# Optimization experiments

Measured on AMD Instinct MI355X. Metric: run time of the kernel, lower is better.

Reference implementation:

```python
import jax, jax.numpy as jnp
from jax import lax

D_MODEL = 1024
BATCH = 2
SEQ = 8192
DEPTH = 2

GRID_W = 64
CTX_LEN = 256
N_EVEN = (DEPTH + 1) // 2
N_ODD = DEPTH // 2
N_MOD = 6
EPS = 1e-6
NEG = -1e30
D_LRU = D_MODEL // 2
LRU_HEADS = 8
LRU_HEAD_DIM = D_LRU // LRU_HEADS
LRU_C = 8.0
CONV_A_W = 4
D_SC = D_MODEL // 2
CONV_B_W = 3
RC_IN_WIDTH = 2 * D_LRU + 3 * D_SC
HEAD_DIM = 64
N_Q_HEADS = D_MODEL // HEAD_DIM
N_KV_HEADS = 4
GQA_GROUP = N_Q_HEADS // N_KV_HEADS
D_Q = N_Q_HEADS * HEAD_DIM
D_KV = N_KV_HEADS * HEAD_DIM
WINDOW = 128
BLOCK = 128
ROPE_BASE = 10000.0
ROPE_FREQS = HEAD_DIM // 4
D_FF = -(-8 * D_MODEL // (3 * 256)) * 256


def rmsnorm(x, g):
    x32 = x.astype(jnp.float32)
    y = x32 * lax.rsqrt(jnp.mean(x32 * x32, axis=-1, keepdims=True) + EPS)
    return (y * g.astype(jnp.float32)).astype(x.dtype)


def modulate(h, shift, scale):
    return h * (1 + scale) + shift


def swiglu(h, w_in, w_out):
    g, u = jnp.split(h @ w_in, 2, axis=-1)
    return (jax.nn.silu(g) * u) @ w_out


def depthwise_conv(x, w, pad):
    return lax.conv_general_dilated(
        x, w[:, None, :], window_strides=(1,), padding=[pad],
        dimension_numbers=('NWC', 'WIO', 'NWC'), feature_group_count=x.shape[-1])


def block_diag(x, w, b):
    B_, T, _ = x.shape
    xh = x.reshape(B_, T, LRU_HEADS, LRU_HEAD_DIM)
    return (jnp.einsum('bthi,hij->bthj', xh, w) + b).reshape(B_, T, D_LRU)


def rglru_coeffs(xc, r_w, r_b, i_w, i_b, lam):
    r = jax.nn.sigmoid(block_diag(xc, r_w, r_b).astype(jnp.float32))
    ig = jax.nn.sigmoid(block_diag(xc, i_w, i_b).astype(jnp.float32))
    log_a = -LRU_C * r * jax.nn.softplus(-lam.astype(jnp.float32))
    a = jnp.exp(log_a)
    mult = jnp.sqrt(jnp.maximum(-jnp.expm1(2.0 * log_a), 1e-12))
    return a, mult * ig * xc.astype(jnp.float32)


def _lin_combine(left, right):
    a_l, b_l = left
    a_r, b_r = right
    return a_r * a_l, a_r * b_l + b_r


def linear_scan(a, b, h0):
    a_cum, b_cum = lax.associative_scan(_lin_combine, (a, b), axis=1)
    h = a_cum * h0[:, None, :] + b_cum
    return h, h[:, -1]


def bidir_rglru(xc_c, xc_l, r_w, r_b, i_w, i_b, lam):
    outs_c, outs_l = [], []
    for d in range(2):
        ac, bc = rglru_coeffs(xc_c, r_w[d], r_b[d], i_w[d], i_b[d], lam[d])
        al, bl = rglru_coeffs(xc_l, r_w[d], r_b[d], i_w[d], i_b[d], lam[d])
        if d == 1:
            ac, bc, al, bl = (jnp.flip(t, axis=1) for t in (ac, bc, al, bl))
        hc, hc_last = linear_scan(ac, bc, jnp.zeros_like(ac[:, 0]))
        hl, _ = linear_scan(al, bl, hc_last)
        if d == 1:
            hc, hl = jnp.flip(hc, axis=1), jnp.flip(hl, axis=1)
        outs_c.append(hc)
        outs_l.append(hl)
    return outs_c[0] + outs_c[1], outs_l[0] + outs_l[1]


def rc_mixer(hc, hl, w_in, conv_a_w, conv_a_b, r_w, r_b, i_w, i_b, lam, conv_b_w, w_out, ctx_out):
    splits = [D_LRU, 2 * D_LRU, 2 * D_LRU + D_SC, 2 * D_LRU + 2 * D_SC]
    xa_c, ga_c, bg_c, cg_c, v_c = jnp.split(hc @ w_in, splits, axis=-1)
    xa_l, ga_l, bg_l, cg_l, v_l = jnp.split(hl @ w_in, splits, axis=-1)
    xa_c = depthwise_conv(xa_c, conv_a_w, (2, 1)) + conv_a_b
    xa_l = depthwise_conv(xa_l, conv_a_w, (2, 1)) + conv_a_b
    hsum_c, hsum_l = bidir_rglru(xa_c, xa_l, r_w, r_b, i_w, i_b, lam)

    def merge(hsum, ga, bg, cg, v):
        ya = hsum.astype(ga.dtype) * jax.nn.gelu(ga)
        yb = bg * depthwise_conv(cg * v, conv_b_w, (1, 1))
        return jnp.concatenate([ya, yb], axis=-1) @ w_out

    yl = merge(hsum_l, ga_l, bg_l, cg_l, v_l)
    yc = merge(hsum_c, ga_c, bg_c, cg_c, v_c) if ctx_out else None
    return yc, yl


def rope_2d(x, cos, sin):
    S = x.shape[1]
    bshape = (1, S) + (1,) * (x.ndim - 3) + (2, ROPE_FREQS)
    c, s = cos.reshape(bshape), sin.reshape(bshape)
    xr = x.reshape(x.shape[:-1] + (2, 2, ROPE_FREQS))
    x1, x2 = xr[..., 0, :], xr[..., 1, :]
    out = jnp.stack([x1 * c - x2 * s, x2 * c + x1 * s], axis=-2)
    return out.reshape(x.shape)


def attn_mixer(hc, hl, w_qkv, sink, w_out, cos, sin, ctx_out):
    B_, S, _ = hl.shape
    T = hc.shape[1]
    nb = S // BLOCK
    scale = HEAD_DIM ** -0.5

    def qkv(h):
        L = h.shape[1]
        q, k, v = jnp.split(h @ w_qkv, [D_Q, D_Q + D_KV], axis=-1)
        return (q.reshape(B_, L, N_KV_HEADS, GQA_GROUP, HEAD_DIM),
                k.reshape(B_, L, N_KV_HEADS, HEAD_DIM),
                v.reshape(B_, L, N_KV_HEADS, HEAD_DIM))

    ql, kl, vl = qkv(hl)
    qc, kc, vc = qkv(hc)
    ql, kl = rope_2d(ql, cos, sin), rope_2d(kl, cos, sin)
    sink32 = sink.astype(jnp.float32).reshape(N_KV_HEADS, GQA_GROUP, 1, 1)

    qb = ql.reshape(B_, nb, BLOCK, N_KV_HEADS, GQA_GROUP, HEAD_DIM) * scale

    def band(t):
        tb = t.reshape(B_, nb, BLOCK, N_KV_HEADS, HEAD_DIM)
        tp = jnp.pad(tb, ((0, 0), (1, 1), (0, 0), (0, 0), (0, 0)))
        return jnp.concatenate([tp[:, :-2], tp[:, 1:-1], tp[:, 2:]], axis=2)

    kw, vw = band(kl), band(vl)
    qi = jnp.arange(BLOCK)[:, None]
    kj = jnp.arange(3 * BLOCK)[None, :]
    in_window = jnp.abs(kj - BLOCK - qi) <= WINDOW
    kblk = jnp.arange(nb)[:, None] + (jnp.arange(3 * BLOCK) // BLOCK)[None, :] - 1
    valid = (kblk >= 0) & (kblk < nb)
    mask = in_window[None] & valid[:, None, :]

    s_win = jnp.einsum('bnqhgd,bnkhd->bnhgqk', qb, kw).astype(jnp.float32)
    s_win = jnp.where(mask[None, :, None, None], s_win, NEG)
    s_ctx = jnp.einsum('bnqhgd,bchd->bnhgqc', qb, kc).astype(jnp.float32)
    m = jnp.maximum(jnp.maximum(s_win.max(-1, keepdims=True), s_ctx.max(-1, keepdims=True)), sink32)
    e_win = jnp.exp(s_win - m)
    e_ctx = jnp.exp(s_ctx - m)
    denom = e_win.sum(-1, keepdims=True) + e_ctx.sum(-1, keepdims=True) + jnp.exp(sink32 - m)
    o = (jnp.einsum('bnhgqk,bnkhd->bnhgqd', e_win.astype(vl.dtype), vw)
         + jnp.einsum('bnhgqc,bchd->bnhgqd', e_ctx.astype(vl.dtype), vc))
    o = (o / denom.astype(o.dtype)).transpose(0, 1, 4, 2, 3, 5).reshape(B_, S, D_Q)
    yl = o @ w_out

    yc = None
    if ctx_out:
        sc = jnp.einsum('bihgd,bjhd->bhgij', qc * scale, kc).astype(jnp.float32)
        mc = jnp.maximum(sc.max(-1, keepdims=True), sink32)
        ec = jnp.exp(sc - mc)
        dc = ec.sum(-1, keepdims=True) + jnp.exp(sink32 - mc)
        oc = jnp.einsum('bhgij,bjhd->bhgid', ec.astype(vc.dtype), vc) / dc.astype(vc.dtype)
        yc = oc.transpose(0, 3, 1, 2, 4).reshape(B_, T, D_Q) @ w_out
    return yc, yl


def setup_inputs(seed: int = 0) -> dict:
    key = jax.random.key(seed)
    ks = iter(jax.random.split(key, 40))
    D = D_MODEL

    def nrm(shape, scale):
        return jax.random.normal(next(ks), shape, jnp.float32) * scale

    a_c = jax.random.uniform(next(ks), (N_EVEN, 2, D_LRU), jnp.float32, minval=0.9, maxval=0.999)
    sig = a_c ** (1.0 / LRU_C)
    rc_lambda = jnp.log(sig) - jnp.log1p(-sig)
    return {
        "x": nrm((BATCH, SEQ, D), 1.0),
        "c": nrm((BATCH, D), 1.0),
        "ctx": nrm((BATCH, CTX_LEN, D), 1.0),
        "c_ctx": nrm((D,), 1.0),
        "ada_w": nrm((DEPTH, D, N_MOD * D), 0.5 * D ** -0.5),
        "ada_b": nrm((DEPTH, N_MOD * D), 0.02),
        "norm_mix_g": 1.0 + nrm((DEPTH, D), 0.05),
        "norm_ffn_g": 1.0 + nrm((DEPTH, D), 0.05),
        "norm_final_g": 1.0 + nrm((D,), 0.05),
        "ffn_w_in": nrm((DEPTH, D, 2 * D_FF), D ** -0.5),
        "ffn_w_out": nrm((DEPTH, D_FF, D), D_FF ** -0.5),
        "rc_w_in": nrm((N_EVEN, D, RC_IN_WIDTH), D ** -0.5),
        "rc_conv_a_w": nrm((N_EVEN, CONV_A_W, D_LRU), CONV_A_W ** -0.5),
        "rc_conv_a_b": nrm((N_EVEN, D_LRU), 0.02),
        "rc_gate_r_w": nrm((N_EVEN, 2, LRU_HEADS, LRU_HEAD_DIM, LRU_HEAD_DIM), LRU_HEAD_DIM ** -0.5),
        "rc_gate_r_b": nrm((N_EVEN, 2, LRU_HEADS, LRU_HEAD_DIM), 0.02),
        "rc_gate_i_w": nrm((N_EVEN, 2, LRU_HEADS, LRU_HEAD_DIM, LRU_HEAD_DIM), LRU_HEAD_DIM ** -0.5),
        "rc_gate_i_b": nrm((N_EVEN, 2, LRU_HEADS, LRU_HEAD_DIM), 0.02),
        "rc_lambda": rc_lambda,
        "rc_conv_b_w": nrm((N_EVEN, CONV_B_W, D_SC), CONV_B_W ** -0.5),
        "rc_w_out": nrm((N_EVEN, D_LRU + D_SC, D), (D_LRU + D_SC) ** -0.5),
        "at_w_qkv": nrm((N_ODD, D, D_Q + 2 * D_KV), D ** -0.5),
        "at_sink": nrm((N_ODD, N_Q_HEADS), 0.5),
        "at_w_out": nrm((N_ODD, D_Q, D), D_Q ** -0.5),
    }


def reference(x, c, ctx, c_ctx, ada_w, ada_b, norm_mix_g, norm_ffn_g, norm_final_g,
              ffn_w_in, ffn_w_out, rc_w_in, rc_conv_a_w, rc_conv_a_b, rc_gate_r_w, rc_gate_r_b,
              rc_gate_i_w, rc_gate_i_b, rc_lambda, rc_conv_b_w, rc_w_out,
              at_w_qkv, at_sink, at_w_out):
    S = x.shape[1]
    ROWS = S // GRID_W
    row = jnp.repeat(jnp.arange(ROWS), GRID_W).astype(jnp.float32)
    col = jnp.tile(jnp.arange(GRID_W), ROWS).astype(jnp.float32)
    inv_freq = ROPE_BASE ** (-jnp.arange(ROPE_FREQS, dtype=jnp.float32) / ROPE_FREQS)
    ang = jnp.stack([row[:, None] * inv_freq, col[:, None] * inv_freq], axis=1)
    cos, sin = jnp.cos(ang).astype(x.dtype), jnp.sin(ang).astype(x.dtype)

    silu_c = jax.nn.silu(c)
    silu_cc = jax.nn.silu(c_ctx)
    xl, xc = x, ctx
    for i in range(DEPTH):
        last = i == DEPTH - 1
        j = i // 2
        mod_l = jnp.split((silu_c @ ada_w[i] + ada_b[i])[:, None, :], N_MOD, axis=-1)
        mod_c = jnp.split(silu_cc @ ada_w[i] + ada_b[i], N_MOD, axis=-1)
        sh1_l, sc1_l, g1_l, sh2_l, sc2_l, g2_l = mod_l
        sh1_c, sc1_c, g1_c, sh2_c, sc2_c, g2_c = mod_c

        hl = modulate(rmsnorm(xl, norm_mix_g[i]), sh1_l, sc1_l)
        hc = modulate(rmsnorm(xc, norm_mix_g[i]), sh1_c, sc1_c)
        if i % 2 == 0:
            yc, yl = rc_mixer(hc, hl, rc_w_in[j], rc_conv_a_w[j], rc_conv_a_b[j],
                              rc_gate_r_w[j], rc_gate_r_b[j], rc_gate_i_w[j], rc_gate_i_b[j],
                              rc_lambda[j], rc_conv_b_w[j], rc_w_out[j], not last)
        else:
            yc, yl = attn_mixer(hc, hl, at_w_qkv[j], at_sink[j], at_w_out[j], cos, sin, not last)

        xl = xl + g1_l * yl
        hl = modulate(rmsnorm(xl, norm_ffn_g[i]), sh2_l, sc2_l)
        xl = xl + g2_l * swiglu(hl, ffn_w_in[i], ffn_w_out[i])
        if not last:
            xc = xc + g1_c * yc
            hc = modulate(rmsnorm(xc, norm_ffn_g[i]), sh2_c, sc2_c)
            xc = xc + g2_c * swiglu(hc, ffn_w_in[i], ffn_w_out[i])
    return rmsnorm(xl, norm_final_g)
```

## Files before the change

kernel.hip:

```cpp
#include <hip/hip_runtime.h>
#include <hip/hip_cooperative_groups.h>
#include <cstdio>
#include <cstdint>
namespace cg = cooperative_groups;
namespace pg8 {
#define PG8_LAS __attribute__((address_space(3)))
typedef unsigned short bf16_t;
typedef short bf16x8 __attribute__((ext_vector_type(8)));
typedef float f32x4 __attribute__((ext_vector_type(4)));
typedef unsigned u32x4 __attribute__((ext_vector_type(4)));
constexpr int BM = 256, BK = 64, HALF = 128, HTB = HALF * BK * 2  , STAGE_BYTES = 8 * HTB, NXCD = 8, WGM = 8;

__host__ __device__ __forceinline__ int lds_byte(int r, int c) { const int st = (r >> 4) * 2 + (c >> 5), rr = r & 15, cc = c & 31, ob = rr * 64 + cc * 2; return st * 1024 + (ob ^ (((ob >> 9) & 1) << 5)); }
__host__ __device__ __forceinline__ void stage_rc(int b, int& R, int& C) { const int st = b / 1024, sb = b % 1024, swz = sb ^ (((sb >> 9) & 1) << 5); R = (st >> 1) * 16 + swz / 64; C = (st & 1) * 32 + (swz % 64) / 2; }
__host__ __device__ __forceinline__ int perm32(int rho) { const int n = rho >> 4, i = rho & 15; return 8 * (i >> 2) + 4 * n + (i & 3); }

struct Unit { int pm, pn, ord; };
struct Gemm { const bf16_t* A; const bf16_t* Bt; int M, N, K, ld; };

struct StaticOrder {
    int nM, nN, nwg, G, c;
    __host__ __device__ void init(int M, int N, int G_, int c_) { nM = M / BM; nN = N / BM; nwg = nM * nN; G = G_; c = c_; }
    __host__ __device__ bool next(int i, Unit& u) const {
        const long L = (long)i * G + c; if (L >= nwg) return false;
// ... 373 lines not shown
            const int l = it / 96, n0 = (it % 96) * 64, cl = lane & 15, ksub = lane >> 4;
            f32x4 a0 = {0.f, 0.f, 0.f, 0.f}, a1 = a0, a2 = a0;
            const float* wbase = a.in[4] + (size_t)l * 1024 * 6144 + n0 + 4 * cl;
#pragma unroll 16
            for (int i = 0; i < 32; ++i) { const int k = 128 * wave + 4 * i + ksub;
                const f32x4 w = *(const f32x4*)(wbase + (size_t)k * 6144);
                const float s0 = siluf_(a.in[1][k]), s1 = siluf_(a.in[1][1024 + k]), s2 = siluf_(a.in[3][k]);
                a0 += w * s0; a1 += w * s1; a2 += w * s2; }
#pragma unroll
            for (int j = 0; j < 4; ++j) { a0[j] += __shfl_xor(a0[j], 16); a0[j] += __shfl_xor(a0[j], 32); a1[j] += __shfl_xor(a1[j], 16); a1[j] += __shfl_xor(a1[j], 32); a2[j] += __shfl_xor(a2[j], 16); a2[j] += __shfl_xor(a2[j], 32); }
            if (ksub == 0) {
#pragma unroll
                for (int j = 0; j < 4; ++j) { red[(wave * 3 + 0) * 64 + 4 * cl + j] = a0[j]; red[(wave * 3 + 1) * 64 + 4 * cl + j] = a1[j]; red[(wave * 3 + 2) * 64 + 4 * cl + j] = a2[j]; } }
            __syncthreads();
            if (tid < 192) { const int bs = tid >> 6, col = tid & 63; float s = a.in[5][l * 6144 + n0 + col];
#pragma unroll
                for (int w = 0; w < 8; ++w) s += red[(w * 3 + bs) * 64 + col];
                MOD[(size_t)(l * 3 + bs) * 6144 + n0 + col] = s; }
        }
        __syncthreads();
    }
}

DI void norm_mod_phase(const float* srcL, const float* srcC, int nrows, const float* g, const float* mod, int shk, int sck, bf16* dst, int wave, int lane) {
    const int gw = blockIdx.x * NWAVES + wave, NGW = gridDim.x * NWAVES;
    for (int row = gw; row < nrows; row += NGW) {
        const float* src = row < ML ? srcL + (size_t)row * DM : srcC + (size_t)(row - ML) * DM;
        const float* mb = mod + bsel(row) * 6144;
        const f32x4* x4 = (const f32x4*)src + lane;
        f32x4 v[4]; float ss = 0.f;
#pragma unroll
        for (int j = 0; j < 4; ++j) { v[j] = x4[64 * j]; ss += (v[j][0] * v[j][0] + v[j][1] * v[j][1]) + (v[j][2] * v[j][2] + v[j][3] * v[j][3]); }
        const float rstd = 1.0f / sqrtf(wave_sum(ss) * (1.f / DM) + 1e-6f);
        u32x2* o = (u32x2*)(dst + (size_t)row * DM) + lane;
#pragma unroll
        for (int j = 0; j < 4; ++j) { const f32x4 gg = ((const f32x4*)g)[lane + 64 * j], sc = ((const f32x4*)(mb + sck * 1024))[lane + 64 * j], sh = ((const f32x4*)(mb + shk * 1024))[lane + 64 * j];
            const f32x4 y = (v[j] * rstd * gg) * (sc + 1.0f) + sh; o[64 * j] = pack4(y); }
    }
}
DI void final_norm_phase(const float* X, const float* g, float* out, int wave, int lane) {
    const int gw = blockIdx.x * NWAVES + wave, NGW = gridDim.x * NWAVES;
    for (int row = gw; row < ML; row += NGW) {
        const f32x4* x4 = (const f32x4*)(X + (size_t)row * DM) + lane;
        f32x4 v[4]; float ss = 0.f;
#pragma unroll
        for (int j = 0; j < 4; ++j) { v[j] = x4[64 * j]; ss += (v[j][0] * v[j][0] + v[j][1] * v[j][1]) + (v[j][2] * v[j][2] + v[j][3] * v[j][3]); }
        const float rstd = 1.0f / sqrtf(wave_sum(ss) * (1.f / DM) + 1e-6f);
        f32x4* o = (f32x4*)(out + (size_t)row * DM) + lane;
#pragma unroll
        for (int j = 0; j < 4; ++j) o[64 * j] = v[j] * rstd * ((const f32x4*)g)[lane + 64 * j];
    }
}

DI void aux_phase(const Args& a, int tid, int wave, int lane) {
    unsigned char* ws = a.ws;
    const float* MOD = (const float*)(ws + WS_MOD);
    float* GM = (float*)(ws + WS_GM); float* BV = (float*)(ws + WS_BV);
    const int gt = blockIdx.x * 512 + tid, NT = gridDim.x * 512;
    for (int idx = gt; idx < 9 * 1024; idx += NT) { const int c = idx & 1023, bs = (idx >> 10) % 3, which = idx / 3072;
        const float g = which == 0 ? a.in[7][c] : (which == 1 ? a.in[6][DM + c] : a.in[7][DM + c]);
        const float sc = MOD[(size_t)((which == 0 ? 0 : 1) * 3 + bs) * 6144 + (which == 1 ? 1 : 4) * 1024 + c];
        GM[idx] = g * (1.0f + sc); }
    const int gw = blockIdx.x * NWAVES + wave, NGW = gridDim.x * NWAVES;
    for (int it = gw; it < 2 * DFF + NQKV + 2 * DFF; it += NGW) {
        int which, n; if (it < 2 * DFF) { which = 0; n = it; } else if (it < 2 * DFF + NQKV) { which = 1; n = it - 2 * DFF; } else { which = 2; n = it - 2 * DFF - NQKV; }
        const bf16* Bt = (const bf16*)(ws + (which == 0 ? WS_WFIN0 : (which == 1 ? WS_WQKV : WS_WFIN1))) + (size_t)n * DM + 16 * lane;
        const int N = which == 1 ? NQKV : 2 * DFF;
        const float* shb = MOD + (size_t)((which == 0 ? 0 : 1) * 3) * 6144 + (which == 1 ? 0 : 3) * 1024 + 16 * lane;
        const u32x4 w0 = *(const u32x4*)Bt, w1 = *(const u32x4*)(Bt + 8);
        const f32x4 wv[4] = {unpack4((u32x2){w0.x, w0.y}), unpack4((u32x2){w0.z, w0.w}), unpack4((u32x2){w1.x, w1.y}), unpack4((u32x2){w1.z, w1.w})};
        float acc[3];
#pragma unroll
        for (int bs = 0; bs < 3; ++bs) { float s_ = 0.f;
#pragma unroll
            for (int q = 0; q < 4; ++q) { const f32x4 sh = *(const f32x4*)(shb + bs * 6144 + 4 * q); s_ += (wv[q][0] * sh[0] + wv[q][1] * sh[1]) + (wv[q][2] * sh[2] + wv[q][3] * sh[3]); }
            acc[bs] = wave_sum(s_); }
        if (lane == 0) { float* o = BV + (size_t)which * 3 * (2 * DFF) + n; o[0] = acc[0]; o[N] = acc[1]; o[2 * N] = acc[2]; }
    }
}

constexpr int RG_UNITS = NB * NCH * 8;
typedef _Float16 f16x4_t __attribute__((ext_vector_type(4)));
DI u32x2 pack4h(f32x4 v) { f16x4_t h = __builtin_convertvector(v, f16x4_t); return __builtin_bit_cast(u32x2, h); }
DI f32x4 unpack4h(u32x2 u) { return __builtin_convertvector(__builtin_bit_cast(f16x4_t, u), f32x4); }
DI unsigned short* rg_acum_ptr(const Args& a, int unit) { return (unsigned short*)(a.ws + WS_X) + (size_t)unit * 4096; }
DI unsigned short* rg_bcum_ptr(const Args& a, int unit) { return (unsigned short*)a.out + (size_t)unit * 4096; }
template <int CTRL, int RMASK> DI float dppf(float oldv, float v) {
    return __builtin_bit_cast(float, __builtin_amdgcn_update_dpp(__builtin_bit_cast(int, oldv), __builtin_bit_cast(int, v), CTRL, RMASK, 0xf, false));
}
#define RG_SCAN_STEP(CTRL, RMASK) do { _Pragma("unroll") for (int r = 0; r < 16; ++r) { const float am = aR[r], bm = aI[r]; \
        const float ap = dppf<CTRL, RMASK>(1.0f, am), bp = dppf<CTRL, RMASK>(0.0f, bm); aR[r] = am * ap; aI[r] = __builtin_fmaf(am, bp, bm); } } while (0)
template <int D, int MT_> DI void rg1_quarter(const float (&xc)[2][16], const bf16x8 (&xb)[4], const LAS unsigned char* gwl, const LAS float* pv,
                                              unsigned short* acum, unsigned short* bcum, float* SUMA, float* SUMB, int lane, size_t sbase) {
    const int hi = lane >> 5;
    f32x16 aR, aI;
#pragma unroll
    for (int i = 0; i < 16; ++i) { aR[i] = 0.f; aI[i] = 0.f; }
#pragma unroll
    for (int ks = 0; ks < 4; ++ks) {
        const bf16x8 wr_ = *(const LAS bf16x8*)(gwl + ((((D * 2 + 0) * 2 + MT_) * 4 + ks) * 64 + lane) * 16);
        const bf16x8 wi_ = *(const LAS bf16x8*)(gwl + ((((D * 2 + 1) * 2 + MT_) * 4 + ks) * 64 + lane) * 16);
        aR = __builtin_amdgcn_mfma_f32_32x32x16_bf16(wr_, xb[ks], aR, 0, 0, 0);
        aI = __builtin_amdgcn_mfma_f32_32x32x16_bf16(wi_, xb[ks], aI, 0, 0, 0);
    }
#pragma unroll
    for (int rq = 0; rq < 4; ++rq) {
        const int c0 = 32 * MT_ + 8 * rq + 4 * hi;
        const f32x4 rb4 = *(const LAS f32x4*)(pv + 320 + D * 64 + c0), ib4 = *(const LAS f32x4*)(pv + 448 + D * 64 + c0), lm4 = *(const LAS f32x4*)(pv + 576 + D * 64 + c0);
#pragma unroll
        for (int j = 0; j < 4; ++j) { const int r = 4 * rq + j;
            const float rr = __builtin_amdgcn_rcpf(1.0f + __builtin_amdgcn_exp2f(__builtin_fmaf(aR[r], -LOG2E, rb4[j])));
            const float ii = __builtin_amdgcn_rcpf(1.0f + __builtin_amdgcn_exp2f(__builtin_fmaf(aI[r], -LOG2E, ib4[j])));
            const float av = __builtin_amdgcn_exp2f(rr * lm4[j]);
            const float mult = __builtin_amdgcn_sqrtf(fmaxf(__builtin_fmaf(-av, av, 1.0f), 1e-12f));
            aR[r] = av; aI[r] = mult * ii * xc[MT_][r]; }
    }
// ... 127 lines not shown
                H4[d][rq] = *(const f32x4*)(hin + d * DLRU + 8 * rq); }
        u32x2 gau[4];
#pragma unroll
        for (int rq = 0; rq < 4; ++rq) gau[rq] = *(const u32x2*)(U + (size_t)row * RCW + DLRU + head * 64 + 32 * mt + 8 * rq + 4 * hi);
#pragma unroll
        for (int rq = 0; rq < 4; ++rq) { const f32x4 ga = unpack4(gau[rq]); f32x4 y;
#pragma unroll
            for (int j = 0; j < 4; ++j) { const float h0 = __builtin_fmaf(A4[0][rq][j], H4[0][rq][j], B4[0][rq][j]), h1 = __builtin_fmaf(A4[1][rq][j], H4[1][rq][j], B4[1][rq][j]);
                y[j] = (h0 + __shfl_xor(h1, 31)) * gelu_tanh(ga[j]); }
            *(u32x2*)(Y + (size_t)row * DM + head * 64 + 32 * mt + 8 * rq + 4 * hi) = pack4(y); }
    }
}
DI void sc_phase(const Args& a, int wave, int lane) {
    unsigned char* ws = a.ws;
    const bf16* U = (const bf16*)(ws + WS_R1);
    bf16* Y = (bf16*)(ws + WS_HB);
    const float* convB = a.in[19];
    const int gw = blockIdx.x * NWAVES + wave, NGW = gridDim.x * NWAVES;
    f32x4 w[3][2];
#pragma unroll
    for (int k = 0; k < 3; ++k) { w[k][0] = *(const f32x4*)(convB + k * DLRU + 8 * lane); w[k][1] = *(const f32x4*)(convB + k * DLRU + 8 * lane + 4); }
    for (int tile = gw; tile < MT / 8; tile += NGW) {
        const int row0 = tile * 8;
        const int seq0 = row0 < ML ? (row0 & ~(SEQ - 1)) : ML + ((row0 - ML) & ~(CTX - 1)), seqlen = row0 < ML ? SEQ : CTX;
        const bf16* up = U + (size_t)row0 * RCW + 8 * lane;
        u32x4 cgr[10], vr[10], bgr[8];
#pragma unroll
        for (int i = 0; i < 10; ++i) { const int r = row0 - 1 + i; const bool ok = (r >= seq0) && (r < seq0 + seqlen); const bf16* q = up + (ptrdiff_t)(ok ? i - 1 : 0) * RCW;
            cgr[i] = *(const u32x4*)(q + 3 * DLRU); vr[i] = *(const u32x4*)(q + 4 * DLRU); if (!ok) { cgr[i] = (u32x4){0u, 0u, 0u, 0u}; } }
#pragma unroll
        for (int i = 0; i < 8; ++i) bgr[i] = *(const u32x4*)(up + (size_t)i * RCW + 2 * DLRU);
        f32x4 p[10][2];
#pragma unroll
        for (int i = 0; i < 10; ++i) { p[i][0] = unpack4((u32x2){cgr[i].x, cgr[i].y}) * unpack4((u32x2){vr[i].x, vr[i].y}); p[i][1] = unpack4((u32x2){cgr[i].z, cgr[i].w}) * unpack4((u32x2){vr[i].z, vr[i].w}); }
#pragma unroll
        for (int i = 0; i < 8; ++i) {
            const f32x4 o0 = unpack4((u32x2){bgr[i].x, bgr[i].y}) * (w[0][0] * p[i][0] + w[1][0] * p[i + 1][0] + w[2][0] * p[i + 2][0]);
            const f32x4 o1 = unpack4((u32x2){bgr[i].z, bgr[i].w}) * (w[0][1] * p[i][1] + w[1][1] * p[i + 1][1] + w[2][1] * p[i + 2][1]);
            const u32x2 q0 = pack4(o0), q1 = pack4(o1);
            *(u32x4*)(Y + (size_t)(row0 + i) * DM + DLRU + 8 * lane) = (u32x4){q0.x, q0.y, q1.x, q1.y}; }
    }
}

constexpr int ATT_TB = 64 * 144;
DI int att_nt(int u) { const int q64 = (u >> 2) & 127; const int lo = q64 - 2 < 0 ? 0 : q64 - 2, hi = q64 + 2 > 127 ? 127 : q64 + 2; return hi - lo + 1 + 4; }
DI void att_load(const bf16* KV, int u, int t, int srow, int sch, u32x4& kreg, u32x4& vreg) {
    const int hk = u & 3, q64 = (u >> 2) & 127, b = u >> 9;
    const int kt_lo = q64 - 2 < 0 ? 0 : q64 - 2, kt_hi = q64 + 2 > 127 ? 127 : q64 + 2, nwin = kt_hi - kt_lo + 1;
    const int rowk = (t < nwin) ? (b * SEQ + (kt_lo + t) * 64 + srow) : (ML + b * CTX + (t - nwin) * 64 + srow);
    const bf16* kp = KV + (size_t)rowk * 512 + hk * 64 + sch * 8; kreg = *(const u32x4*)kp; vreg = *(const u32x4*)(kp + 256);
}
DI void att_store(LAS unsigned char* base, int srow, int sch, const u32x4& kreg, const u32x4& vreg) {
    *(LAS u32x4*)(base + srow * 144 + sch * 16) = kreg;
    LAS bf16* vt = (LAS bf16*)(base + ATT_TB + (sch * 8) * 144 + srow * 2);
    vt[0 * 72] = (bf16)(vreg.x & 0xffffu); vt[1 * 72] = (bf16)(vreg.x >> 16); vt[2 * 72] = (bf16)(vreg.y & 0xffffu); vt[3 * 72] = (bf16)(vreg.y >> 16);
    vt[4 * 72] = (bf16)(vreg.z & 0xffffu); vt[5 * 72] = (bf16)(vreg.z >> 16); vt[6 * 72] = (bf16)(vreg.w & 0xffffu); vt[7 * 72] = (bf16)(vreg.w >> 16);
}
DI void att_tile(const LAS unsigned char* kb_, const bf16x8 (&qr)[4], float& m, float& l, f32x16 (&o)[2], bool edge, int kt, int qrow, int r32, int hi) {
    const LAS unsigned char* vb_ = kb_ + ATT_TB;
    f32x16 p[2];
#pragma unroll
    for (int i = 0; i < 16; ++i) { p[0][i] = 0.f; p[1][i] = 0.f; }
#pragma unroll
    for (int sub = 0; sub < 2; ++sub)
#pragma unroll
        for (int d0 = 0; d0 < 4; ++d0) { const bf16x8 kf = *(const LAS bf16x8*)(kb_ + (32 * sub + r32) * 144 + (16 * d0 + 8 * hi) * 2);
            p[sub] = __builtin_amdgcn_mfma_f32_32x32x16_bf16(kf, qr[d0], p[sub], 0, 0, 0); }
    if (edge) {
#pragma unroll
        for (int sub = 0; sub < 2; ++sub)
#pragma unroll
            for (int r = 0; r < 16; ++r) { const int kpos = kt * 64 + 32 * sub + (r & 3) + 8 * (r >> 2) + 4 * hi; const int df = kpos - qrow;
                if (df > 128 || df < -128) p[sub][r] = -1e30f; }
    }
    float mx = p[0][0];
#pragma unroll
    for (int r = 1; r < 16; ++r) mx = fmaxf(mx, p[0][r]);
#pragma unroll
    for (int r = 0; r < 16; ++r) mx = fmaxf(mx, p[1][r]);
    mx = fmaxf(mx, __shfl_xor(mx, 32));
    const float mnew = fmaxf(m, mx), sc = __builtin_amdgcn_exp2f(m - mnew); m = mnew;
    float ls = 0.f;
#pragma unroll
    for (int sub = 0; sub < 2; ++sub)
#pragma unroll
        for (int r = 0; r < 16; ++r) { const float e = __builtin_amdgcn_exp2f(p[sub][r] - m); p[sub][r] = e; ls += e; }
    l = l * sc + ls;
#pragma unroll
    for (int i = 0; i < 16; ++i) { o[0][i] *= sc; o[1][i] *= sc; }
    bf16x8 pb[4];
#pragma unroll
    for (int ks = 0; ks < 4; ++ks) { const int sub = ks >> 1, r0 = 8 * (ks & 1);
        u32x4 w; w.x = pk2(p[sub][r0], p[sub][r0 + 1]); w.y = pk2(p[sub][r0 + 2], p[sub][r0 + 3]); w.z = pk2(p[sub][r0 + 4], p[sub][r0 + 5]); w.w = pk2(p[sub][r0 + 6], p[sub][r0 + 7]);
        pb[ks] = __builtin_bit_cast(bf16x8, w); }
#pragma unroll
    for (int dt = 0; dt < 2; ++dt)
#pragma unroll
        for (int ks = 0; ks < 4; ++ks) { const LAS unsigned char* vp = vb_ + (32 * dt + r32) * 144 + (16 * ks + 4 * hi) * 2;
            const u32x2 lo = *(const LAS u32x2*)vp, hi2 = *(const LAS u32x2*)(vp + 16);
            u32x4 w; w.x = lo.x; w.y = lo.y; w.z = hi2.x; w.w = hi2.y;
            o[dt] = __builtin_amdgcn_mfma_f32_32x32x16_bf16(__builtin_bit_cast(bf16x8, w), pb[ks], o[dt], 0, 0, 0); }
}
DI void attn_phase(const Args& a, LAS unsigned char* lds, int tid, int lane, int wave) {
    unsigned char* ws = a.ws;
    const bf16* Q = (const bf16*)(ws + WS_Q); const bf16* KV = (const bf16*)(ws + WS_KV);
    bf16* O = (bf16*)(ws + WS_O);
    const float* sink = a.in[22];
    const int r32 = lane & 31, hi = lane >> 5, srow = tid >> 3, sch = tid & 7;
    const int G = gridDim.x, NU = NB * 128 * 4;
    const int u0 = blockIdx.x;
    if (u0 >= NU) return;
    for (int ubase = u0; ubase < NU; ubase += 4 * G) {
        const int c1 = att_nt(ubase);
        const int c2 = c1 + ((ubase + G < NU) ? att_nt(ubase + G) : 0);
        const int c3 = c2 + ((ubase + 2 * G < NU) ? att_nt(ubase + 2 * G) : 0);
        const int T = c3 + ((ubase + 3 * G < NU) ? att_nt(ubase + 3 * G) : 0);
#define ATT_DECODE(g, uu, tt) do { const int i_ = ((g) >= c1) + ((g) >= c2) + ((g) >= c3); uu = ubase + i_ * G; tt = (g) - (i_ == 0 ? 0 : (i_ == 1 ? c1 : (i_ == 2 ? c2 : c3))); } while (0)
        u32x4 k0, v0, k1, v1;
        { att_load(KV, ubase, 0, srow, sch, k0, v0); if (T > 1) { int uu, tt; ATT_DECODE(1, uu, tt); att_load(KV, uu, tt, srow, sch, k1, v1); } }
        int cu = ubase, ct = 0, cnt = c1;
        bf16x8 qr[4], qn[4];
        float m, l; f32x16 o[2];
#define ATT_QLOAD(dst, uu) do { const int hk_ = (uu) & 3, q64_ = ((uu) >> 2) & 127, b_ = (uu) >> 9; const int head_ = hk_ * 4 + (wave >> 1), qrow_ = q64_ * 64 + (wave & 1) * 32 + r32; \
            _Pragma("unroll") for (int d0 = 0; d0 < 4; ++d0) dst[d0] = *(const bf16x8*)(Q + (size_t)(b_ * SEQ + qrow_) * DM + head_ * 64 + 16 * d0 + 8 * hi); } while (0)
#define ATT_INIT(uu) do { const int head_ = ((uu) & 3) * 4 + (wave >> 1); m = sink[head_] * LOG2E; l = (hi == 0) ? 1.f : 0.f; \
            _Pragma("unroll") for (int i = 0; i < 16; ++i) { o[0][i] = 0.f; o[1][i] = 0.f; } } while (0)
        ATT_QLOAD(qr, cu); ATT_INIT(cu);
        att_store(lds, srow, sch, k0, v0);
        __syncthreads();
#define ATT_ITER(f, KL, VL, KS, VS, CB, SB) do { \
            if ((f) + 2 < T) { int uu_, tt_; ATT_DECODE((f) + 2, uu_, tt_); att_load(KV, uu_, tt_, srow, sch, KL, VL); } \
            const bool last_ = (ct == cnt - 1); const bool more_ = last_ && ((f) + 1 < T); \
            if (more_) ATT_QLOAD(qn, cu + G); \
            { const int q64_ = (cu >> 2) & 127; const int kt_lo_ = q64_ - 2 < 0 ? 0 : q64_ - 2; const int nwin_ = cnt - 4; const int kt_ = kt_lo_ + ct; \
              const bool edge_ = (ct < nwin_) && (kt_ == q64_ - 2 || kt_ == q64_ + 2); \
              att_tile(lds + (CB) * 2 * ATT_TB, qr, m, l, o, edge_, kt_, q64_ * 64 + (wave & 1) * 32 + r32, r32, hi); } \
            if ((f) + 1 < T) att_store(lds + (SB) * 2 * ATT_TB, srow, sch, KS, VS); \
            __syncthreads(); \
            if (last_) { const int hk_ = cu & 3, q64_ = (cu >> 2) & 127, b_ = cu >> 9; const int head_ = hk_ * 4 + (wave >> 1), qrow_ = q64_ * 64 + (wave & 1) * 32 + r32; \
                const float lt_ = l + __shfl_xor(l, 32), inv_ = 1.0f / lt_; bf16* op_ = O + (size_t)(b_ * SEQ + qrow_) * DM + head_ * 64; \
                _Pragma("unroll") for (int dt = 0; dt < 2; ++dt) _Pragma("unroll") for (int rq = 0; rq < 4; ++rq) { \
                    f32x4 v_ = {o[dt][4 * rq] * inv_, o[dt][4 * rq + 1] * inv_, o[dt][4 * rq + 2] * inv_, o[dt][4 * rq + 3] * inv_}; *(u32x2*)(op_ + 32 * dt + 8 * rq + 4 * hi) = pack4(v_); } \
                if (more_) { cu += G; ct = 0; cnt = att_nt(cu); _Pragma("unroll") for (int d0 = 0; d0 < 4; ++d0) qr[d0] = qn[d0]; ATT_INIT(cu); } } \
            else { ++ct; } } while (0)
        for (int f = 0; f < T; f += 2) {
            ATT_ITER(f, k0, v0, k1, v1, 0, 1);
            if (f + 1 < T) ATT_ITER(f + 1, k1, v1, k0, v0, 1, 0);
        }
#undef ATT_ITER
#undef ATT_QLOAD
#undef ATT_INIT
#undef ATT_DECODE
    }
}

#define XB_TMO      128
#define XB_XCNT(j)  (256  + 64 * (j))
#define XB_XSUB(j)  (1280 + 64 * (j))
#define XB_XGEN(j)  (2304 + 64 * (j))
#define XB_TOP      3328
#define XB_TOPGEN   3392
#define XCD_BAR_WORDS 3456
#define XB_SPIN_CAP (1u << 18)

__device__ __forceinline__ unsigned xb_ld(unsigned* p)              { return __hip_atomic_load(p, __ATOMIC_RELAXED, __HIP_MEMORY_SCOPE_AGENT); }
__device__ __forceinline__ unsigned xb_add(unsigned* p, unsigned v) { return __hip_atomic_fetch_add(p, v, __ATOMIC_RELAXED, __HIP_MEMORY_SCOPE_AGENT); }
__device__ __forceinline__ unsigned xb_xcc_id() { return (unsigned)__builtin_amdgcn_s_getreg((3 << 11) | 20) & 0xFu; }
#define XB_SPIN(cond, bar) do { unsigned _sp = 0; while (cond) { __builtin_amdgcn_s_sleep(1); \
    if ((++_sp & 255u) == 0u) { if (xb_ld(&(bar)[XB_TMO])) break; if (_sp > XB_SPIN_CAP) { atomicAdd(&(bar)[XB_TMO], 1u); break; } } } } while (0)

struct XcdBarrier {
    unsigned* bar; unsigned x;
    volatile LAS unsigned* st;
};

__device__ __forceinline__ XcdBarrier xcd_barrier_post(unsigned* bar, volatile LAS unsigned* st) {
    XcdBarrier b; b.bar = bar; b.x = xb_xcc_id(); b.st = st;
    if (threadIdx.x == 0) (void)xb_add(&bar[XB_XCNT(b.x)], 1u);
    return b;
}
__device__ __forceinline__ void xcd_barrier_complete(unsigned* bar, unsigned x, unsigned& nloc, unsigned& nx) {
    const unsigned G = gridDim.x * gridDim.y * gridDim.z;
    unsigned sum, cnt, mine, sp = 0u;
    for (;;) {
        sum = 0u; cnt = 0u; mine = 0u;
#pragma unroll
        for (unsigned j = 0; j < 16; ++j) { const unsigned c = xb_ld(&bar[XB_XCNT(j)]); sum += c; cnt += (c > 0u) ? 1u : 0u; mine = (j == x) ? c : mine; }
        if (sum == G) break;
        __builtin_amdgcn_s_sleep(1);
// ... 81 lines not shown
        *(u32x2*)(hb + c) = pack4(xn * *(const f32x4*)(gm + c)); }
    ss = wave_sum(ss);
    if (lane < 16) ssp[lane] = lane == 0 ? ss : 0.f;
}
struct OneUnitCounted {
    int pm, pn, lane; unsigned* cnt;
    DI bool next(int i, pg8::Unit& u) const { if (i) return false; u.pm = pm; u.pn = pn; return true; }
    DI void a_ready(const pg8::Unit&) const {}
    DI void done(const pg8::Unit&) const { __threadfence(); if (lane == 0) __hip_atomic_fetch_add(cnt, 1u, __ATOMIC_RELAXED, __HIP_MEMORY_SCOPE_AGENT); }
};
DI void wait_count(unsigned* cnt, unsigned want, int tid) {
    if (tid == 0) { unsigned sp = 0;
        while (__hip_atomic_load(cnt, __ATOMIC_RELAXED, __HIP_MEMORY_SCOPE_AGENT) < want) { __builtin_amdgcn_s_sleep(2); if (++sp > (1u << 22)) break; }
        __builtin_amdgcn_fence(__ATOMIC_ACQUIRE, "agent"); asm volatile("s_waitcnt vmcnt(0)" ::: "memory"); }
    __syncthreads();
}

constexpr int N_PHASES = 18;
__global__ void __launch_bounds__(NWAVES * 64, 2) fwd_kernel(Args a) {
    extern __shared__ __attribute__((aligned(16))) unsigned char lds_raw[];
    LAS unsigned char* lds = (LAS unsigned char*)lds_raw;
    cg::grid_group grid = cg::this_grid();
    const int tid = threadIdx.x, lane = tid & 63, wave = __builtin_amdgcn_readfirstlane(tid >> 6);
    unsigned char* ws = a.ws;
    const int lo = a.ph_lo, hi = a.ph_hi, G = gridDim.x, bx = blockIdx.x;
#ifndef PHASE_MASK
#define PHASE_MASK 0x3ffff
#endif
#define IN(k) (((PHASE_MASK >> (k)) & 1) && lo <= (k) && (k) < hi)
    {
        if (tid < 64) ((LAS unsigned*)(lds + 131072))[tid] = 0u;
        __syncthreads();
    }
    XcdBarrier bar = xcd_barrier_post((unsigned*)(ws + WS_CTL), (volatile LAS unsigned*)(lds + 131072 + 64));
    if (a.ph_lo < 0) grid.sync();
#define GSYNC() xcd_barrier(bar)
#define SEAM(k) do { if (IN(k) && (k) + 1 < hi) GSYNC(); } while (0)
#ifndef RPT_MASK
#define RPT_MASK 0
#endif
#ifndef RPT_N
#define RPT_N 1
#endif
#ifndef EXTRA_SYNCS
#define EXTRA_SYNCS 0
#endif
#define PHASE(k, ...) do { if (IN(k)) { _Pragma("nounroll") for (int rp_ = 0; rp_ <= ((((RPT_MASK) >> (k)) & 1) ? (RPT_N) : 0); ++rp_) { if (rp_) GSYNC(); __VA_ARGS__; } } SEAM(k); } while (0)
    bf16* HB = (bf16*)(ws + WS_HB); float* X = (float*)(ws + WS_X);
    bf16* U = (bf16*)(ws + WS_R1); bf16* FH = (bf16*)(ws + WS_R1);
    const float* MOD = (const float*)(ws + WS_MOD); const float* GM = (const float*)(ws + WS_GM); const float* BV = (const float*)(ws + WS_BV); float* SSP = (float*)(ws + WS_SSP);
    const float* xin = a.in[0]; const float* ctxin = a.in[2];

    PHASE(0, prologue(a, lds, tid, lane, wave););
    PHASE(1, norm_mod_phase(xin, ctxin, MT, a.in[6], MOD, 0, 1, HB, wave, lane); aux_phase(a, tid, wave, lane););
    PHASE(2, pg8::Gemm g{HB, (const bf16*)(ws + WS_WRCIN), MT, RCW, DM}; pg8::StaticOrder S; S.init(MT, RCW, G, bx);
        EpiStore E{U, RCW}; pg8::gemm_phase<EpiStore, pg8::StaticOrder, true, true>(lds, g, S, E););
    PHASE(3, rg1_phase(a, lds, tid, lane, wave););
    PHASE(4, rg_carry_phase(a, lds, wave, lane); sc_phase(a, wave, lane););
    PHASE(5, rg3_phase(a, wave, lane););
    PHASE(6, const bool split6 = (G == 256);
        if (split6) {
            { pg8::Gemm g{HB, (const bf16*)(ws + WS_WRCOUT), ML, DM, DM, 0}; pg8::StaticOrder S; S.init(ML, DM, G, bx);
              EpiResid E{xin, ctxin, X, MOD + 2 * 1024, (bf16*)a.out, GM, SSP}; pg8::gemm_phase<EpiResid, pg8::StaticOrder, true, true>(lds, g, S, E); }
            unsigned* cnt6 = (unsigned*)(ws + WS_CTL) + CTL_CTXCNT + 64;
            if (bx < 32) { const int sl = bx & 3, cu_ = bx >> 2;
                pg8::Gemm g2{HB + (size_t)ML * DM + sl * 256, (const bf16*)(ws + WS_WRCOUT) + sl * 256, MC, DM, 256, DM}; OneUnitCounted S2{cu_ >> 2, cu_ & 3, lane, cnt6};
                EpiPartial E2{(float*)(ws + WS_PART) + (size_t)sl * MC * DM}; pg8::gemm_phase<EpiPartial, OneUnitCounted, true, true>(lds, g2, S2, E2); }
            else if (bx < 96) { wait_count(cnt6, 8u * 32u, tid);
                ctx_finish_row(a, (bx - 32) * NWAVES + wave, lane, ctxin, MOD + (size_t)2 * 6144 + 2 * 1024, GM + 2 * 1024, (bf16*)a.out); }
        } else { pg8::Gemm g{HB, (const bf16*)(ws + WS_WRCOUT), MT, DM, DM, 0}; pg8::StaticOrder S; S.init(MT, DM, G, bx);
            EpiResid E{xin, ctxin, X, MOD + 2 * 1024, (bf16*)a.out, GM, SSP}; pg8::gemm_phase<EpiResid, pg8::StaticOrder, true, true>(lds, g, S, E); });
    PHASE(8, pg8::Gemm g{(const bf16*)a.out, (const bf16*)(ws + WS_WFIN0), MT, 2 * DFF, DM, 0}; CtxFirstOrder S{G, bx, lane, (unsigned*)(ws + WS_CTL) + CTL_CTXCNT};
        rstd_table(lds, SSP, S, tid); EpiSwiGLU E{FH, DFF, lds, BV}; pg8::gemm_phase<EpiSwiGLU, CtxFirstOrder, true, true>(lds, g, S, E);
        {
            const int nfull = (FIN_CTX_UNITS + FIN_LAT_UNITS) % G, su = bx - nfull;
            if (nfull != 0 && G - nfull >= 32 && su >= 0 && su < 32) {
                wait_count((unsigned*)(ws + WS_CTL) + CTL_CTXCNT, 8u * FIN_CTX_UNITS, tid);
                const int sl = su & 3, cu_ = su >> 2, k0 = sl < 2 ? sl * 768 : 1536 + (sl - 2) * 640, klen = sl < 2 ? 768 : 640;
                pg8::Gemm g2{FH + (size_t)ML * DFF + k0, (const bf16*)(ws + WS_WFOUT0) + k0, MC, DM, klen, DFF}; OneUnit S2{cu_ >> 2, cu_ & 3};
                EpiPartial E2{(float*)(ws + WS_PART) + (size_t)sl * MC * DM}; pg8::gemm_phase<EpiPartial, OneUnit, true, true>(lds, g2, S2, E2);
            }
        });
    PHASE(9, const int nfull9 = (FIN_CTX_UNITS + FIN_LAT_UNITS) % G; const bool split9 = nfull9 != 0 && G - nfull9 >= 32;
        if (split9) { { const int rc = bx * NWAVES + wave; if (rc < MC) ctx_finish_row(a, rc, lane, X + (size_t)ML * DM, MOD + (size_t)2 * 6144 + 5 * 1024, GM + 3072 + 2 * 1024, HB); }
            pg8::Gemm g{FH, (const bf16*)(ws + WS_WFOUT0), ML, DM, DFF, 0}; pg8::StaticOrder S; S.init(ML, DM, G, bx);
            EpiResid E{X, X + (size_t)ML * DM, X, MOD + 5 * 1024, HB, GM + 3072, SSP}; pg8::gemm_phase<EpiResid, pg8::StaticOrder, true, true>(lds, g, S, E); }
        else { pg8::Gemm g{FH, (const bf16*)(ws + WS_WFOUT0), MT, DM, DFF, 0}; pg8::StaticOrder S; S.init(MT, DM, G, bx);
            EpiResid E{X, X + (size_t)ML * DM, X, MOD + 5 * 1024, HB, GM + 3072, SSP}; pg8::gemm_phase<EpiResid, pg8::StaticOrder, true, true>(lds, g, S, E); });
    const float* MOD1 = MOD + 3 * 6144;
    PHASE(11, pg8::Gemm g{HB, (const bf16*)(ws + WS_WQKV), MT, NQKV, DM}; pg8::StaticOrder S; S.init(MT, NQKV, G, bx);
        EpiQKV E{(bf16*)(ws + WS_Q), (bf16*)(ws + WS_KV), (const float*)(ws + WS_ROPEC), (const float*)(ws + WS_ROPES), lds, BV + 3 * 2 * DFF}; rstd_table(lds, SSP, S, tid);
        pg8::gemm_phase<EpiQKV, pg8::StaticOrder, true, true>(lds, g, S, E););
    PHASE(12, attn_phase(a, lds, tid, lane, wave););
    PHASE(13, pg8::Gemm g{(const bf16*)(ws + WS_O), (const bf16*)(ws + WS_WAOUT), ML, DM, DM}; pg8::StaticOrder S; S.init(ML, DM, G, bx);
        EpiResid E{X, X + (size_t)ML * DM, X, MOD1 + 2 * 1024, HB, GM + 2 * 3072, SSP}; pg8::gemm_phase<EpiResid, pg8::StaticOrder, true, true>(lds, g, S, E););
    PHASE(15, pg8::Gemm g{HB, (const bf16*)(ws + WS_WFIN1), ML, 2 * DFF, DM}; pg8::StaticOrder S; S.init(ML, 2 * DFF, G, bx);
        rstd_table(lds, SSP, S, tid); EpiSwiGLU E{FH, DFF, lds, BV + 2 * 3 * 2 * DFF}; pg8::gemm_phase<EpiSwiGLU, pg8::StaticOrder, true, true>(lds, g, S, E););
    PHASE(16, pg8::Gemm g{FH, (const bf16*)(ws + WS_WFOUT1), ML, DM, DFF}; pg8::StaticOrder S; S.init(ML, DM, G, bx);
        EpiResid E{X, X + (size_t)ML * DM, X, MOD1 + 5 * 1024, nullptr, nullptr, nullptr}; pg8::gemm_phase<EpiResid, pg8::StaticOrder, true, true>(lds, g, S, E););
    PHASE(17, final_norm_phase(X, a.in[8], a.out, wave, lane););
    for (int es_ = 0; es_ < EXTRA_SYNCS; ++es_) GSYNC();
#undef IN
#undef SEAM
}

#ifndef MK_MULTI
#define MK_MULTI 0
#endif
extern "C" void kernel_launch(void* const* d_in, const int* in_sizes, int n_in, void* d_out, int out_size, void* d_ws, size_t ws_size, hipStream_t stream) {
// ... 25 lines not shown
```

Before: 1.203 ms.

## Use LDS transpose reads for attention V, zero-init MFMA, move aux work into GEMM tail

V tiles are now stored row-major in LDS with a single vector store and read back through ds_read_tr16_b64 transpose loads. Before, each thread scattered eight 16-bit stores into a transposed layout. The score MFMA chain takes a hoisted zero accumulator instead of clearing registers every tile. The auxiliary gate/bias precompute moves from phase 1 into the tail of the phase-2 GEMM, where it runs on blocks left idle by the last partial wave of tiles. This may add imbalance if the leftover block count is small.

```diff
diff --git a/kernel.hip b/kernel.hip
--- a/kernel.hip
+++ b/kernel.hip
@@ -449,16 +449,16 @@
     }
 }
 
-DI void aux_phase(const Args& a, int tid, int wave, int lane) {
+DI void aux_phase(const Args& a, int tid, int wave, int lane, int brank, int nblk) {
     unsigned char* ws = a.ws;
     const float* MOD = (const float*)(ws + WS_MOD);
     float* GM = (float*)(ws + WS_GM); float* BV = (float*)(ws + WS_BV);
-    const int gt = blockIdx.x * 512 + tid, NT = gridDim.x * 512;
+    const int gt = brank * 512 + tid, NT = nblk * 512;
     for (int idx = gt; idx < 9 * 1024; idx += NT) { const int c = idx & 1023, bs = (idx >> 10) % 3, which = idx / 3072;
         const float g = which == 0 ? a.in[7][c] : (which == 1 ? a.in[6][DM + c] : a.in[7][DM + c]);
         const float sc = MOD[(size_t)((which == 0 ? 0 : 1) * 3 + bs) * 6144 + (which == 1 ? 1 : 4) * 1024 + c];
         GM[idx] = g * (1.0f + sc); }
-    const int gw = blockIdx.x * NWAVES + wave, NGW = gridDim.x * NWAVES;
+    const int gw = brank * NWAVES + wave, NGW = nblk * NWAVES;
     for (int it = gw; it < 2 * DFF + NQKV + 2 * DFF; it += NGW) {
         int which, n; if (it < 2 * DFF) { which = 0; n = it; } else if (it < 2 * DFF + NQKV) { which = 1; n = it - 2 * DFF; } else { which = 2; n = it - 2 * DFF - NQKV; }
         const bf16* Bt = (const bf16*)(ws + (which == 0 ? WS_WFIN0 : (which == 1 ? WS_WQKV : WS_WFIN1))) + (size_t)n * DM + 16 * lane;
@@ -692,20 +692,17 @@
 }
 DI void att_store(LAS unsigned char* base, int srow, int sch, const u32x4& kreg, const u32x4& vreg) {
     *(LAS u32x4*)(base + srow * 144 + sch * 16) = kreg;
-    LAS bf16* vt = (LAS bf16*)(base + ATT_TB + (sch * 8) * 144 + srow * 2);
-    vt[0 * 72] = (bf16)(vreg.x & 0xffffu); vt[1 * 72] = (bf16)(vreg.x >> 16); vt[2 * 72] = (bf16)(vreg.y & 0xffffu); vt[3 * 72] = (bf16)(vreg.y >> 16);
-    vt[4 * 72] = (bf16)(vreg.z & 0xffffu); vt[5 * 72] = (bf16)(vreg.z >> 16); vt[6 * 72] = (bf16)(vreg.w & 0xffffu); vt[7 * 72] = (bf16)(vreg.w >> 16);
-}
-DI void att_tile(const LAS unsigned char* kb_, const bf16x8 (&qr)[4], float& m, float& l, f32x16 (&o)[2], bool edge, int kt, int qrow, int r32, int hi) {
+    *(LAS u32x4*)(base + ATT_TB + srow * 144 + sch * 16) = vreg;
+}
+typedef short v4i16_t __attribute__((ext_vector_type(4)));
+DI void att_tile(const LAS unsigned char* kb_, const bf16x8 (&qr)[4], float& m, float& l, f32x16 (&o)[2], const f32x16& zero16, bool edge, int kt, int qrow, int r32, int hi, int lane) {
     const LAS unsigned char* vb_ = kb_ + ATT_TB;
     f32x16 p[2];
 #pragma unroll
-    for (int i = 0; i < 16; ++i) { p[0][i] = 0.f; p[1][i] = 0.f; }
-#pragma unroll
     for (int sub = 0; sub < 2; ++sub)
 #pragma unroll
         for (int d0 = 0; d0 < 4; ++d0) { const bf16x8 kf = *(const LAS bf16x8*)(kb_ + (32 * sub + r32) * 144 + (16 * d0 + 8 * hi) * 2);
-            p[sub] = __builtin_amdgcn_mfma_f32_32x32x16_bf16(kf, qr[d0], p[sub], 0, 0, 0); }
+            p[sub] = __builtin_amdgcn_mfma_f32_32x32x16_bf16(kf, qr[d0], d0 == 0 ? zero16 : p[sub], 0, 0, 0); }
     if (edge) {
 #pragma unroll
         for (int sub = 0; sub < 2; ++sub)
@@ -733,13 +730,14 @@
     for (int ks = 0; ks < 4; ++ks) { const int sub = ks >> 1, r0 = 8 * (ks & 1);
         u32x4 w; w.x = pk2(p[sub][r0], p[sub][r0 + 1]); w.y = pk2(p[sub][r0 + 2], p[sub][r0 + 3]); w.z = pk2(p[sub][r0 + 4], p[sub][r0 + 5]); w.w = pk2(p[sub][r0 + 6], p[sub][r0 + 7]);
         pb[ks] = __builtin_bit_cast(bf16x8, w); }
+    const LAS unsigned char* vtb = vb_ + (4 * hi + ((lane & 15) >> 2)) * 144 + (16 * ((lane >> 4) & 1) + 4 * (lane & 3)) * 2;
 #pragma unroll
     for (int dt = 0; dt < 2; ++dt)
 #pragma unroll
-        for (int ks = 0; ks < 4; ++ks) { const LAS unsigned char* vp = vb_ + (32 * dt + r32) * 144 + (16 * ks + 4 * hi) * 2;
-            const u32x2 lo = *(const LAS u32x2*)vp, hi2 = *(const LAS u32x2*)(vp + 16);
-            u32x4 w; w.x = lo.x; w.y = lo.y; w.z = hi2.x; w.w = hi2.y;
-            o[dt] = __builtin_amdgcn_mfma_f32_32x32x16_bf16(__builtin_bit_cast(bf16x8, w), pb[ks], o[dt], 0, 0, 0); }
+        for (int ks = 0; ks < 4; ++ks) { const LAS unsigned char* vp = vtb + (16 * ks) * 144 + (32 * dt) * 2;
+            const v4i16_t lo = __builtin_amdgcn_ds_read_tr16_b64_v4i16((LAS v4i16_t*)vp), hi2 = __builtin_amdgcn_ds_read_tr16_b64_v4i16((LAS v4i16_t*)(vp + 8 * 144));
+            const bf16x8 av = __builtin_shufflevector(lo, hi2, 0, 1, 2, 3, 4, 5, 6, 7);
+            o[dt] = __builtin_amdgcn_mfma_f32_32x32x16_bf16(av, pb[ks], o[dt], 0, 0, 0); }
 }
 DI void attn_phase(const Args& a, LAS unsigned char* lds, int tid, int lane, int wave) {
     unsigned char* ws = a.ws;
@@ -748,6 +746,10 @@
     const float* sink = a.in[22];
     const int r32 = lane & 31, hi = lane >> 5, srow = tid >> 3, sch = tid & 7;
     const int G = gridDim.x, NU = NB * 128 * 4;
+    f32x16 zero16;
+#pragma unroll
+    for (int i = 0; i < 16; ++i) zero16[i] = 0.f;
+    asm volatile("" : "+v"(zero16));
     const int u0 = blockIdx.x;
     if (u0 >= NU) return;
     for (int ubase = u0; ubase < NU; ubase += 4 * G) {
@@ -774,7 +776,7 @@
             if (more_) ATT_QLOAD(qn, cu + G); \
             { const int q64_ = (cu >> 2) & 127; const int kt_lo_ = q64_ - 2 < 0 ? 0 : q64_ - 2; const int nwin_ = cnt - 4; const int kt_ = kt_lo_ + ct; \
               const bool edge_ = (ct < nwin_) && (kt_ == q64_ - 2 || kt_ == q64_ + 2); \
-              att_tile(lds + (CB) * 2 * ATT_TB, qr, m, l, o, edge_, kt_, q64_ * 64 + (wave & 1) * 32 + r32, r32, hi); } \
+              att_tile(lds + (CB) * 2 * ATT_TB, qr, m, l, o, zero16, edge_, kt_, q64_ * 64 + (wave & 1) * 32 + r32, r32, hi, lane); } \
             if ((f) + 1 < T) att_store(lds + (SB) * 2 * ATT_TB, srow, sch, KS, VS); \
             __syncthreads(); \
             if (last_) { const int hk_ = cu & 3, q64_ = (cu >> 2) & 127, b_ = cu >> 9; const int head_ = hk_ * 4 + (wave >> 1), qrow_ = q64_ * 64 + (wave & 1) * 32 + r32; \
@@ -962,9 +964,13 @@
     const float* xin = a.in[0]; const float* ctxin = a.in[2];
 
     PHASE(0, prologue(a, lds, tid, lane, wave););
-    PHASE(1, norm_mod_phase(xin, ctxin, MT, a.in[6], MOD, 0, 1, HB, wave, lane); aux_phase(a, tid, wave, lane););
-    PHASE(2, pg8::Gemm g{HB, (const bf16*)(ws + WS_WRCIN), MT, RCW, DM}; pg8::StaticOrder S; S.init(MT, RCW, G, bx);
-        EpiStore E{U, RCW}; pg8::gemm_phase<EpiStore, pg8::StaticOrder, true, true>(lds, g, S, E););
+    PHASE(1, norm_mod_phase(xin, ctxin, MT, a.in[6], MOD, 0, 1, HB, wave, lane););
+    PHASE(2, pg8::Gemm g{HB, (const bf16*)(ws + WS_WRCIN), MT, RCW, DM, 0}; pg8::StaticOrder S; S.init(MT, RCW, G, bx);
+        EpiStore E{U, RCW}; pg8::gemm_phase<EpiStore, pg8::StaticOrder, true, true>(lds, g, S, E);
+        {
+            const int nfull2 = ((MT / 256) * (RCW / 256)) % G;
+            if (nfull2 == 0 || G - nfull2 < 16) aux_phase(a, tid, wave, lane, bx, G); else if (bx >= nfull2) aux_phase(a, tid, wave, lane, bx - nfull2, G - nfull2);
+        });
     PHASE(3, rg1_phase(a, lds, tid, lane, wave););
     PHASE(4, rg_carry_phase(a, lds, wave, lane); sc_phase(a, wave, lane););
     PHASE(5, rg3_phase(a, wave, lane););
```

After: 1.185 ms. Within noise of the previous version (-1.5%).
